# Kernel tuning notes

Hardware: AMD Instinct MI355X
Metric: run time of the kernel (lower is better)

Reference implementation:

```python
"""Hybrid chunk-causal streaming-encoder block (Hymba-style parallel head groups).

Each layer:
  1. RMSNorm -> one combined input projection whose columns are split between
     mixer A (multi-scale causal pooling, 4 channel groups, windows 2/4/8/16)
     and mixer B (chunked spatial-gating unit, 8 head groups with 128x128
     block lower-triangular position-mixing matrices), outputs concatenated
     over head groups -> one output projection -> residual add.
  2. RMSNorm -> 4-head cross-attention into 256 memory tokens -> residual add.
  3. RMSNorm -> dense SwiGLU FFN -> residual add.
Final RMSNorm.

Inputs:  x (BATCH, SEQ, D_MODEL), mem (BATCH, 256, D_MODEL), per-layer weights
         stacked with a leading DEPTH axis.
Output:  (BATCH, SEQ, D_MODEL)
"""
import jax, jax.numpy as jnp
from jax import lax

D_MODEL = 2048
BATCH = 4
SEQ = 4096
DEPTH = 1

CHUNK = 64
N_MEM = 256
EPS = 1e-6
D_MIX = D_MODEL
D_POOL = D_MIX // 2
POOL_WINDOWS = (2, 4, 8, 16)
N_POOL_GROUPS = len(POOL_WINDOWS)
POOL_GROUP_DIM = D_POOL // N_POOL_GROUPS
D_SGU = D_MIX - D_POOL
SGU_BLOCK = 128
N_SGU_HEADS = 8
SGU_HEAD_DIM = D_SGU // N_SGU_HEADS
D_IN = D_POOL + 2 * D_SGU
N_XATTN_HEADS = 4
XATTN_HEAD_DIM = D_MODEL // N_XATTN_HEADS
D_FF = ((8 * D_MODEL // 3 + 255) // 256) * 256


def rmsnorm(x, g):
    x32 = x.astype(jnp.float32)
    y = x32 * lax.rsqrt(jnp.mean(x32 * x32, axis=-1, keepdims=True) + EPS)
    return (y * g.astype(jnp.float32)).astype(x.dtype)


def multiscale_pool(a, pool_w, pool_scale):
    """Mixer A. a: (B, S, D_POOL) -> (B, S, D_POOL).
    Group g: trailing mean over POOL_WINDOWS[g] positions (cumulative-sum form,
    divided by the number of available positions) minus the token itself,
    then a per-group linear map and a per-channel scale."""
    B, S, _ = a.shape
    a32 = a.astype(jnp.float32)
    csum = jnp.cumsum(a32, axis=1)
    pos = jnp.arange(1, S + 1, dtype=jnp.float32)[None, :, None]
    outs = []
    for g, w in enumerate(POOL_WINDOWS):
        sl = slice(g * POOL_GROUP_DIM, (g + 1) * POOL_GROUP_DIM)
        c = csum[..., sl]
        prev = jnp.pad(c, ((0, 0), (w, 0), (0, 0)))[:, :S]
        mean = (c - prev) / jnp.minimum(pos, float(w))
        outs.append(mean - a32[..., sl])
    p = jnp.stack(outs, axis=2).astype(a.dtype)
    y = jnp.einsum('bsgc,gcd->bsgd', p, pool_w)
    return y.reshape(B, S, D_POOL) * pool_scale


def spatial_gating(uv, sgu_norm_g, w_spatial, b_spatial):
    """Mixer B. uv: (B, S, 2*D_SGU) -> (B, S, D_SGU).
    u * (W_s v + b) with W_s a 128x128 position-mixing matrix per head group,
    masked block lower-triangular over CHUNK-sized blocks (chunk-causal)."""
    B, S, _ = uv.shape
    u, v = uv[..., :D_SGU], uv[..., D_SGU:]
    v = rmsnorm(v, sgu_norm_g)
    v = v.reshape(B, S // SGU_BLOCK, SGU_BLOCK, N_SGU_HEADS, SGU_HEAD_DIM)
    t = jnp.arange(SGU_BLOCK)
    mask = (t[None, :] // CHUNK) <= (t[:, None] // CHUNK)
    ws = jnp.where(mask[None], w_spatial, 0.0)
    mixed = jnp.einsum('hts,bnshc->bnthc', ws, v)
    mixed = mixed + b_spatial.T[None, None, :, :, None]
    return u * mixed.reshape(B, S, D_SGU)


def memory_cross_attention(h, m, w_q, w_k, w_v, w_o):
    """h: (B, S, D), m: (B, N_MEM, D) -> (B, S, D)."""
    B, S, _ = h.shape
    M = m.shape[1]
    q = (h @ w_q).reshape(B, S, N_XATTN_HEADS, XATTN_HEAD_DIM)
    k = (m @ w_k).reshape(B, M, N_XATTN_HEADS, XATTN_HEAD_DIM)
    v = (m @ w_v).reshape(B, M, N_XATTN_HEADS, XATTN_HEAD_DIM)
    s = jnp.einsum('bshd,bmhd->bhsm', q, k).astype(jnp.float32) * (XATTN_HEAD_DIM ** -0.5)
    p = jax.nn.softmax(s, axis=-1).astype(v.dtype)
    o = jnp.einsum('bhsm,bmhd->bshd', p, v).reshape(B, S, D_MODEL)
    return o @ w_o


def swiglu(h, w_gate, w_up, w_down):
    return (jax.nn.silu(h @ w_gate) * (h @ w_up)) @ w_down


def setup_inputs(seed: int = 0) -> dict:
    key = jax.random.key(seed)
    ks = jax.random.split(key, 24)
    L = DEPTH
    f32 = jnp.float32

    def nrm(k, shape, scale):
        return jax.random.normal(k, shape, f32) * scale

    def gain(k, shape):
        return 1.0 + 0.02 * jax.random.normal(k, shape, f32)

    return {
        "x": jax.random.normal(ks[0], (BATCH, SEQ, D_MODEL), f32),
        "mem": jax.random.normal(ks[1], (BATCH, N_MEM, D_MODEL), f32),
        "norm_mix_g": gain(ks[2], (L, D_MODEL)),
        "w_in": nrm(ks[3], (L, D_MODEL, D_IN), D_MODEL ** -0.5),
        "pool_w": nrm(ks[4], (L, N_POOL_GROUPS, POOL_GROUP_DIM, POOL_GROUP_DIM), POOL_GROUP_DIM ** -0.5),
        "pool_scale": 1.0 + 0.1 * jax.random.normal(ks[5], (L, D_POOL), f32),
        "sgu_norm_g": gain(ks[6], (L, D_SGU)),
        "w_spatial": nrm(ks[7], (L, N_SGU_HEADS, SGU_BLOCK, SGU_BLOCK), SGU_BLOCK ** -0.5),
        "b_spatial": 1.0 + 0.1 * jax.random.normal(ks[8], (L, N_SGU_HEADS, SGU_BLOCK), f32),
        "w_out": nrm(ks[9], (L, D_MIX, D_MODEL), D_MIX ** -0.5),
        "norm_xattn_g": gain(ks[10], (L, D_MODEL)),
        "norm_mem_g": gain(ks[11], (L, D_MODEL)),
        "w_q": nrm(ks[12], (L, D_MODEL, D_MODEL), D_MODEL ** -0.5),
        "w_k": nrm(ks[13], (L, D_MODEL, D_MODEL), D_MODEL ** -0.5),
        "w_v": nrm(ks[14], (L, D_MODEL, D_MODEL), D_MODEL ** -0.5),
        "w_o": nrm(ks[15], (L, D_MODEL, D_MODEL), D_MODEL ** -0.5),
        "norm_ffn_g": gain(ks[16], (L, D_MODEL)),
        "w_gate": nrm(ks[17], (L, D_MODEL, D_FF), D_MODEL ** -0.5),
        "w_up": nrm(ks[18], (L, D_MODEL, D_FF), D_MODEL ** -0.5),
        "w_down": nrm(ks[19], (L, D_FF, D_MODEL), D_FF ** -0.5),
        "final_norm_g": gain(ks[20], (D_MODEL,)),
    }


def reference(x, mem, norm_mix_g, w_in, pool_w, pool_scale, sgu_norm_g, w_spatial,
              b_spatial, w_out, norm_xattn_g, norm_mem_g, w_q, w_k, w_v, w_o,
              norm_ffn_g, w_gate, w_up, w_down, final_norm_g):
    for l in range(DEPTH):
        h = rmsnorm(x, norm_mix_g[l])
        proj = h @ w_in[l]
        y_pool = multiscale_pool(proj[..., :D_POOL], pool_w[l], pool_scale[l])
        y_sgu = spatial_gating(proj[..., D_POOL:], sgu_norm_g[l], w_spatial[l], b_spatial[l])
        x = x + jnp.concatenate([y_pool, y_sgu], axis=-1) @ w_out[l]
        h = rmsnorm(x, norm_xattn_g[l])
        m = rmsnorm(mem, norm_mem_g[l])
        x = x + memory_cross_attention(h, m, w_q[l], w_k[l], w_v[l], w_o[l])
        h = rmsnorm(x, norm_ffn_g[l])
        x = x + swiglu(h, w_gate[l], w_up[l], w_down[l])
    return rmsnorm(x, final_norm_g)
```

## Files before the change

kernel.hip:

```cpp
#include <hip/hip_runtime.h>
#include <hip/hip_cooperative_groups.h>
#include <cstdio>
#include <cstdint>
namespace cg = cooperative_groups;
namespace pg8 {
#define PG8_LAS __attribute__((address_space(3)))
typedef unsigned short bf16_t;
typedef short bf16x8 __attribute__((ext_vector_type(8)));
typedef float f32x4 __attribute__((ext_vector_type(4)));
typedef unsigned u32x4 __attribute__((ext_vector_type(4)));
constexpr int BM = 256, BK = 64, HALF = 128, HTB = HALF * BK * 2  , STAGE_BYTES = 8 * HTB, NXCD = 8, WGM = 8;

__host__ __device__ __forceinline__ int lds_byte(int r, int c) { const int st = (r >> 4) * 2 + (c >> 5), rr = r & 15, cc = c & 31, ob = rr * 64 + cc * 2; return st * 1024 + (ob ^ (((ob >> 9) & 1) << 5)); }
__host__ __device__ __forceinline__ void stage_rc(int b, int& R, int& C) { const int st = b / 1024, sb = b % 1024, swz = sb ^ (((sb >> 9) & 1) << 5); R = (st >> 1) * 16 + swz / 64; C = (st & 1) * 32 + (swz % 64) / 2; }
__host__ __device__ __forceinline__ int perm32(int rho) { const int n = rho >> 4, i = rho & 15; return 8 * (i >> 2) + 4 * n + (i & 3); }

struct Unit { int pm, pn; };
struct Gemm { const bf16_t* A; const bf16_t* Bt; int M, N, K; };

struct StaticOrder {
    int nM, nN, nwg, G, c;
    __host__ __device__ void init(int M, int N, int G_, int c_) { nM = M / BM; nN = N / BM; nwg = nM * nN; G = G_; c = c_; }
    __host__ __device__ bool next(int i, Unit& u) const {
        const long L = (long)i * G + c; if (L >= nwg) return false;
// ... 8 lines not shown
__device__ __forceinline__ unsigned cvt_pk_bf16(float lo, float hi) { unsigned r; asm volatile("v_cvt_pk_bf16_f32 %0, %1, %2" : "=v"(r) : "v"(lo), "v"(hi)); return r; }
typedef unsigned u32x2 __attribute__((ext_vector_type(2)));
constexpr float RMS_EPS = 1e-6f;

struct EpiPlain {
    static constexpr bool PERM = true, AFTER_DRAIN = false;
    bf16_t* O; int ldc;
    __device__ __forceinline__ void operator()(const f32x4 (&acc)[2][2][4][2], const Unit& u, int wr, int wc, int fr, int fq) const {
        const int row0 = u.pm * BM + wr * 64 + fr, col0 = u.pn * BM + wc * 32 + 8 * fq;
#pragma unroll
        for (int ai = 0; ai < 2; ++ai)
#pragma unroll
            for (int m = 0; m < 4; ++m) { bf16_t* rowp = O + (size_t)(row0 + ai * HALF + m * 16) * ldc + col0;
#pragma unroll
                for (int bj = 0; bj < 2; ++bj) { const f32x4 v0 = acc[ai][bj][m][0], v1 = acc[ai][bj][m][1];
                    u32x4 w; w.x = cvt_pk_bf16(v0[0], v0[1]); w.y = cvt_pk_bf16(v0[2], v0[3]); w.z = cvt_pk_bf16(v1[0], v1[1]); w.w = cvt_pk_bf16(v1[2], v1[3]);
                    *(u32x4*)(rowp + bj * HALF) = w; } }
    }
};
struct EpiRowScale {
    static constexpr bool PERM = true, AFTER_DRAIN = false;
    bf16_t* O; int ldc; const float* SS; float inv_n;
    __device__ __forceinline__ void operator()(const f32x4 (&acc)[2][2][4][2], const Unit& u, int wr, int wc, int fr, int fq) const {
        const int row0 = u.pm * BM + wr * 64 + fr, col0 = u.pn * BM + wc * 32 + 8 * fq;
#pragma unroll
        for (int ai = 0; ai < 2; ++ai)
#pragma unroll
            for (int m = 0; m < 4; ++m) { const int row = row0 + ai * HALF + m * 16; bf16_t* rowp = O + (size_t)row * ldc + col0;
                const float rs = 1.0f / sqrtf(SS[row] * inv_n + RMS_EPS);
#pragma unroll
                for (int bj = 0; bj < 2; ++bj) { const f32x4 v0 = acc[ai][bj][m][0] * rs, v1 = acc[ai][bj][m][1] * rs;
                    u32x4 w; w.x = cvt_pk_bf16(v0[0], v0[1]); w.y = cvt_pk_bf16(v0[2], v0[3]); w.z = cvt_pk_bf16(v1[0], v1[1]); w.w = cvt_pk_bf16(v1[2], v1[3]);
                    *(u32x4*)(rowp + bj * HALF) = w; } }
    }
};
__device__ __forceinline__ float silu_mul(float g, float u) { return g * u * __builtin_amdgcn_rcpf(1.0f + __expf(-g)); }
struct EpiSwiglu {
    static constexpr bool PERM = true, AFTER_DRAIN = false;
    bf16_t* O; int ldc; const float* SS; float inv_n;
    __device__ __forceinline__ void operator()(const f32x4 (&acc)[2][2][4][2], const Unit& u, int wr, int wc, int fr, int fq) const {
        const int row0 = u.pm * BM + wr * 64 + fr, col0 = u.pn * HALF + wc * 32 + 8 * fq;
#pragma unroll
        for (int ai = 0; ai < 2; ++ai)
#pragma unroll
            for (int m = 0; m < 4; ++m) { const int row = row0 + ai * HALF + m * 16;
                const float rs = 1.0f / sqrtf(SS[row] * inv_n + RMS_EPS);
                const f32x4 g0 = acc[ai][0][m][0] * rs, g1 = acc[ai][0][m][1] * rs, u0 = acc[ai][1][m][0] * rs, u1 = acc[ai][1][m][1] * rs;
                u32x4 w;
                w.x = cvt_pk_bf16(silu_mul(g0[0], u0[0]), silu_mul(g0[1], u0[1])); w.y = cvt_pk_bf16(silu_mul(g0[2], u0[2]), silu_mul(g0[3], u0[3]));
                w.z = cvt_pk_bf16(silu_mul(g1[0], u1[0]), silu_mul(g1[1], u1[1])); w.w = cvt_pk_bf16(silu_mul(g1[2], u1[2]), silu_mul(g1[3], u1[3]));
                *(u32x4*)(O + (size_t)row * ldc + col0) = w; }
    }
};
struct EpiResid {
    static constexpr bool PERM = false, AFTER_DRAIN = false;
    const float* res; float* out; bf16_t* xb; float* SS; int ldc;
    __device__ __forceinline__ void operator()(const f32x4 (&acc)[2][2][4][2], const Unit& u, int wr, int wc, int fr, int fq) const {
        const int col0 = u.pn * BM + wc * 32 + 4 * fq;
#pragma unroll
        for (int ai = 0; ai < 2; ++ai)
#pragma unroll
            for (int m = 0; m < 4; ++m) { const int row = u.pm * BM + ai * HALF + wr * 64 + m * 16 + fr; const size_t off = (size_t)row * ldc + col0; float s = 0.f;
#pragma unroll
                for (int bj = 0; bj < 2; ++bj)
#pragma unroll
                    for (int n = 0; n < 2; ++n) { const f32x4 r = *(const f32x4*)(res + off + bj * HALF + n * 16); const f32x4 v = r + acc[ai][bj][m][n];
                        *(f32x4*)(out + off + bj * HALF + n * 16) = v;
                        if (xb) { u32x2 w; w.x = cvt_pk_bf16(v[0], v[1]); w.y = cvt_pk_bf16(v[2], v[3]); *(u32x2*)(xb + off + bj * HALF + n * 16) = w; }
                        s += (v[0] * v[0] + v[1] * v[1]) + (v[2] * v[2] + v[3] * v[3]); }
                if (SS) { s += __shfl_xor(s, 16); s += __shfl_xor(s, 32); if (fq == 0) unsafeAtomicAdd(SS + row, s); }
                asm volatile("" ::: "memory"); }
    }
};
template <class Epi, class Sched, bool ALIGN_EPI = false, bool SP2 = false>
__device__ __forceinline__ void gemm_phase(PG8_LAS unsigned char* lds, const Gemm g, const Sched& S, const Epi& E) {
    int tid_ = threadIdx.x; asm volatile("" : "+v"(tid_));
    const int tid = tid_, wid = __builtin_amdgcn_readfirstlane(tid >> 6), lane = tid & 63, wr = wid >> 2, wc = wid & 3, fr = lane & 15, fq = lane >> 4;
    const int K = g.K, nt = K / BK;
    unsigned voffA[2], voffB[2];
#pragma unroll
    for (int i = 0; i < 2; ++i) { int R, C; stage_rc(tid * 16 + i * 8192, R, C); const int Rb = Epi::PERM ? ((R & ~31) + perm32(R & 31)) : R;
        voffA[i] = (unsigned)(R * K + C) * 2u; voffB[i] = (unsigned)(Rb * K + C) * 2u; }
    const size_t kstep = (size_t)(BK * 2);
    const size_t hstep = (size_t)HALF * K * 2;
    const size_t tstep = 2 * hstep;
    const unsigned ldsw = (unsigned)wid * 1024u;
    const int aoff = lds_byte(wr * 64 + fr, fq * 8), boff = lds_byte(wc * 32 + fr, fq * 8);
#define PG8_SA(b, h) (((b) * 2 + (h)) * HTB)
#define PG8_SB(b, h) ((4 + (b) * 2 + (h)) * HTB)
#define PG8_STAGE(bufoff, gbase, voff) do { _Pragma("unroll") for (int _i = 0; _i < 2; ++_i) \
        __builtin_amdgcn_global_load_lds((const unsigned*)((const char*)(gbase) + (voff)[_i]), (PG8_LAS unsigned*)(lds + (bufoff) + ldsw + _i * 8192), 16, 0, 0); } while (0)
#define PG8_LDA(dst, b, h) do { _Pragma("unroll") for (int m = 0; m < 4; ++m) _Pragma("unroll") for (int k = 0; k < 2; ++k) dst[m][k] = *(const PG8_LAS bf16x8*)(lds + PG8_SA(b, h) + aoff + m * 2048 + k * 1024); } while (0)
#define PG8_LDB(dst, b, h) do { _Pragma("unroll") for (int n = 0; n < 2; ++n) _Pragma("unroll") for (int k = 0; k < 2; ++k) dst[n][k] = *(const PG8_LAS bf16x8*)(lds + PG8_SB(b, h) + boff + n * 2048 + k * 1024); } while (0)
#define PG8_MMA(ai, bj, At, Bt) do { __builtin_amdgcn_s_setprio(1); _Pragma("unroll") for (int m = 0; m < 4; ++m) _Pragma("unroll") for (int n = 0; n < 2; ++n) _Pragma("unroll") for (int k = 0; k < 2; ++k) \
        acc[ai][bj][m][n] = __builtin_amdgcn_mfma_f32_16x16x32_bf16(Bt[n][k], At[m][k], acc[ai][bj][m][n], 0, 0, 0); __builtin_amdgcn_s_setprio(0); } while (0)
#define PG8_WAIT_V(n) asm volatile("s_waitcnt vmcnt(" #n ")" ::: "memory")
#define PG8_WAIT_L(n) asm volatile("s_waitcnt lgkmcnt(" #n ")" ::: "memory")
#define PG8_BAR __builtin_amdgcn_s_barrier()
#define PG8_SCHED __builtin_amdgcn_sched_barrier(0)
    Unit cur, nxt; int ui = 0;
    if (!S.next(0, cur)) return;
    f32x4 acc[2][2][4][2];
#pragma unroll
    for (int a = 0; a < 2; ++a)
#pragma unroll
        for (int b = 0; b < 2; ++b)
#pragma unroll
            for (int m = 0; m < 4; ++m)
#pragma unroll
                for (int n = 0; n < 2; ++n) acc[a][b][m][n] = (f32x4){0.f, 0.f, 0.f, 0.f};
    bf16x8 At[4][2], B0[2][2], B1[2][2];
    const char* cA = (const char*)g.A + (size_t)cur.pm * tstep; const char* cB = (const char*)g.Bt + (size_t)cur.pn * tstep;
    S.a_ready(cur);
    if constexpr (SP2) {
        PG8_STAGE(PG8_SB(0, 0), cB, voffB); PG8_STAGE(PG8_SB(0, 1), cB + hstep, voffB); PG8_STAGE(PG8_SA(0, 0), cA, voffA); PG8_STAGE(PG8_SA(0, 1), cA + hstep, voffA);
        if (wr == 1) PG8_BAR;
        PG8_WAIT_V(2); PG8_BAR;
        PG8_STAGE(PG8_SB(1, 0), cB + kstep, voffB); PG8_STAGE(PG8_SA(1, 0), cA + kstep, voffA); PG8_STAGE(PG8_SB(1, 1), cB + hstep + kstep, voffB);
        PG8_WAIT_V(6); PG8_BAR;
    } else {
        PG8_STAGE(PG8_SB(0, 0), cB, voffB); PG8_STAGE(PG8_SA(0, 0), cA, voffA); PG8_STAGE(PG8_SB(0, 1), cB + hstep, voffB); PG8_STAGE(PG8_SA(0, 1), cA + hstep, voffA);
        if (wr == 1) PG8_BAR;
        PG8_WAIT_V(4); PG8_BAR;
// ... 23 lines not shown
            PG8_WAIT_L(8); PG8_BAR; PG8_WAIT_L(0); PG8_MMA(0, 0, At, B0); PG8_BAR; PG8_SCHED;
            PG8_LDB(B1, 0, 1); PG8_STAGE(PG8_SB(0, 0), b2, voffB);
            PG8_BAR; PG8_WAIT_L(0); PG8_MMA(0, 1, At, B1); PG8_BAR;
            PG8_LDA(At, 0, 1); PG8_STAGE(PG8_SA(0, 0), a2, voffA);
            PG8_BAR; PG8_WAIT_L(0); PG8_MMA(1, 0, At, B0); PG8_BAR; PG8_SCHED;
            PG8_STAGE(PG8_SB(0, 1), b2 + hstep, voffB);
            PG8_WAIT_V(6); PG8_BAR; PG8_MMA(1, 1, At, B1); PG8_BAR;
            PG8_LDB(B0, 1, 0); PG8_SCHED; PG8_LDA(At, 1, 0); PG8_STAGE(PG8_SA(0, 1), a2 + hstep, voffA);
            PG8_WAIT_L(8); PG8_BAR; PG8_WAIT_L(0); PG8_MMA(0, 0, At, B0); PG8_BAR; PG8_SCHED;
            PG8_LDB(B1, 1, 1); PG8_STAGE(PG8_SB(1, 0), b3, voffB);
            PG8_BAR; PG8_WAIT_L(0); PG8_MMA(0, 1, At, B1); PG8_BAR;
            PG8_LDA(At, 1, 1); PG8_STAGE(PG8_SA(1, 0), a3, voffA);
            PG8_BAR; PG8_WAIT_L(0); PG8_MMA(1, 0, At, B0); PG8_BAR; PG8_SCHED;
            PG8_STAGE(PG8_SB(1, 1), b3 + hstep, voffB);
            PG8_WAIT_V(6); PG8_BAR; PG8_MMA(1, 1, At, B1); PG8_BAR;
            }
        }
        if constexpr (ALIGN_EPI) { if (wr == 0) PG8_BAR; }
        if constexpr (!Epi::AFTER_DRAIN) { E(acc, cur, wr, wc, fr, fq); S.done(cur); }
        if (!has_next) break;
#pragma unroll
        for (int a = 0; a < 2; ++a)
#pragma unroll
            for (int b = 0; b < 2; ++b)
#pragma unroll
                for (int m = 0; m < 4; ++m)
#pragma unroll
                    for (int n = 0; n < 2; ++n) acc[a][b][m][n] = (f32x4){0.f, 0.f, 0.f, 0.f};
        cur = nxt; cA = nA; cB = nB; ++ui;
        if constexpr (ALIGN_EPI) { if (wr == 1) PG8_BAR; }
    }
    PG8_WAIT_V(0);
    if constexpr (!ALIGN_EPI) { if (wr == 0) PG8_BAR; }
    PG8_BAR;
    if constexpr (Epi::AFTER_DRAIN) { E.fused(acc, cur, wr, wc, fr, fq, lds, wid, lane); S.done(cur); }
#undef PG8_SA
#undef PG8_SB
#undef PG8_STAGE
#undef PG8_LDA
#undef PG8_LDB
#undef PG8_MMA
#undef PG8_WAIT_V
#undef PG8_WAIT_L
#undef PG8_BAR
#undef PG8_SCHED
}
}
#define LAS __attribute__((address_space(3)))
using pg8::bf16_t; using pg8::bf16x8; using pg8::f32x4; using pg8::u32x4; using pg8::u32x2; using pg8::cvt_pk_bf16; using pg8::RMS_EPS;
constexpr int BATCH = 4, SEQ = 4096, D = 2048, M = BATCH * SEQ, NMEM = 256, MM = BATCH * NMEM, DFF = 5632, DPOOL = 1024, DSGU = 1024;
constexpr int NWAVES = 8, NTHR = NWAVES * 64;
constexpr int LDS_BYTES = 147456;
constexpr size_t MiB = 1u << 20;
constexpr size_t WS_SS1 = 0, WS_SS2 = 65536, WS_BAR = 131072, WS_ZERO_BYTES = 262144;
constexpr size_t WS_WIN = 1 * MiB, WS_WOUT = 13 * MiB, WS_WQ = 21 * MiB, WS_WK = 29 * MiB, WS_WV = 37 * MiB, WS_WO = 45 * MiB, WS_WGU = 53 * MiB, WS_WD = 97 * MiB;
constexpr size_t WS_PW = 119 * MiB, WS_WSP = 119 * MiB + 512 * 1024;
constexpr size_t WS_MN = 120 * MiB, WS_KB = 124 * MiB, WS_VTM = 128 * MiB;
constexpr size_t WS_XB = 132 * MiB;
constexpr size_t WS_HG = 196 * MiB;
constexpr size_t WS_PAU = 196 * MiB, WS_Q = 196 * MiB, WS_VT = 260 * MiB, WS_Y = 292 * MiB, WS_O = 292 * MiB;
constexpr size_t WS_END = 372 * MiB;

__device__ __forceinline__ float bf_lo(unsigned w) { return __uint_as_float(w << 16); }
__device__ __forceinline__ float bf_hi(unsigned w) { return __uint_as_float(w & 0xffff0000u); }
__device__ __forceinline__ float wave_sum(float v) {
#pragma unroll
    for (int o = 1; o < 64; o <<= 1) v += __shfl_xor(v, o);
    return v;
}
#define LDS_WAIT() asm volatile("s_waitcnt lgkmcnt(0)" ::: "memory")
#define MFMA16(a, b, c) __builtin_amdgcn_mfma_f32_16x16x32_bf16((a), (b), (c), 0, 0, 0)

#define XB_TMO      128
#define XB_XCNT(j)  (256  + 64 * (j))
#define XB_XSUB(j)  (1280 + 64 * (j))
#define XB_XGEN(j)  (2304 + 64 * (j))
#define XB_TOP      3328
#define XB_TOPGEN   3392
#define XCD_BAR_WORDS 3456
#define XB_SPIN_CAP (1u << 18)

__device__ __forceinline__ unsigned xb_ld(unsigned* p)              { return __hip_atomic_load(p, __ATOMIC_RELAXED, __HIP_MEMORY_SCOPE_AGENT); }
__device__ __forceinline__ unsigned xb_add(unsigned* p, unsigned v) { return __hip_atomic_fetch_add(p, v, __ATOMIC_RELAXED, __HIP_MEMORY_SCOPE_AGENT); }
__device__ __forceinline__ unsigned xb_xcc_id() { return (unsigned)__builtin_amdgcn_s_getreg((3 << 11) | 20) & 0xFu; }
#define XB_SPIN(cond, bar) do { unsigned _sp = 0; while (cond) { __builtin_amdgcn_s_sleep(1); \
    if ((++_sp & 255u) == 0u) { if (xb_ld(&(bar)[XB_TMO])) break; if (_sp > XB_SPIN_CAP) { atomicAdd(&(bar)[XB_TMO], 1u); break; } } } } while (0)

struct XcdBarrier {
    unsigned* bar; unsigned x;
    volatile LAS unsigned* st;
};

__device__ __forceinline__ XcdBarrier xcd_barrier_post(unsigned* bar, volatile LAS unsigned* st) {
    XcdBarrier b; b.bar = bar; b.x = xb_xcc_id(); b.st = st;
    if (threadIdx.x == 0) (void)xb_add(&bar[XB_XCNT(b.x)], 1u);
    return b;
}
__device__ __forceinline__ void xcd_barrier_complete(unsigned* bar, unsigned x, unsigned& nloc, unsigned& nx) {
    const unsigned G = gridDim.x * gridDim.y * gridDim.z;
    unsigned sum, cnt, mine, sp = 0u;
    for (;;) {
        sum = 0u; cnt = 0u; mine = 0u;
#pragma unroll
        for (unsigned j = 0; j < 16; ++j) { const unsigned c = xb_ld(&bar[XB_XCNT(j)]); sum += c; cnt += (c > 0u) ? 1u : 0u; mine = (j == x) ? c : mine; }
        if (sum == G) break;
        __builtin_amdgcn_s_sleep(1);
        if ((++sp & 255u) == 0u) { if (xb_ld(&bar[XB_TMO])) break; if (sp > XB_SPIN_CAP) { atomicAdd(&bar[XB_TMO], 1u); break; } }
// ... 4 lines not shown
__device__ __forceinline__ void xcd_barrier(const XcdBarrier& b) {
    asm volatile("s_waitcnt vmcnt(0)" ::: "memory");
    __syncthreads();
    if (threadIdx.x == 0) {
        unsigned* bar = b.bar;
        __builtin_amdgcn_s_waitcnt(0);
        unsigned nloc = b.st[0], nx = b.st[1];
        if (nloc == 0u) { xcd_barrier_complete(bar, b.x, nloc, nx); b.st[0] = nloc; b.st[1] = nx; }
        const unsigned old = xb_add(&bar[XB_XSUB(b.x)], 1u);
        const unsigned gen = old / nloc;
        if (old + 1u == (gen + 1u) * nloc) {
            __builtin_amdgcn_fence(__ATOMIC_RELEASE, "agent");
            asm volatile("s_waitcnt vmcnt(0)" ::: "memory");
            const unsigned og = xb_add(&bar[XB_TOP], 1u);
            const unsigned tg = og / nx;
            if (og + 1u == (tg + 1u) * nx) xb_add(&bar[XB_TOPGEN], 1u);
            else XB_SPIN(xb_ld(&bar[XB_TOPGEN]) == tg, bar);
            __builtin_amdgcn_fence(__ATOMIC_ACQUIRE, "agent");
            xb_add(&bar[XB_XGEN(b.x)], 1u);
            asm volatile("s_waitcnt vmcnt(0)" ::: "memory");
        } else {
            XB_SPIN(xb_ld(&bar[XB_XGEN(b.x)]) == gen, bar);
            __builtin_amdgcn_fence(__ATOMIC_ACQUIRE, "agent");
            asm volatile("s_waitcnt vmcnt(0)" ::: "memory");
        }
    }
    __syncthreads();
}

__device__ __forceinline__ void tr_item(const float* W, int ldw, int k0, int n0, bf16_t* WT, int ldt, int orow0, const float* kgain, const float* nscale, LAS float* scr, int lane) {
#pragma unroll 4
    for (int i = 0; i < 16; ++i) { const int kk = 4 * i + (lane >> 4), nn = (lane & 15) * 4;
        f32x4 v = *(const f32x4*)(W + (size_t)(k0 + kk) * ldw + n0 + nn);
        if (kgain) v = v * kgain[k0 + kk];
        LAS float* s = scr + kk * 65 + nn; s[0] = v[0]; s[1] = v[1]; s[2] = v[2]; s[3] = v[3]; }
    LDS_WAIT();
    const int c = lane & 7;
#pragma unroll
    for (int j = 0; j < 8; ++j) { const int n = (lane >> 3) + 8 * j; const LAS float* s = scr + (8 * c) * 65 + n;
        const float sc = nscale ? nscale[n] : 1.0f;
        u32x4 o; o.x = cvt_pk_bf16(s[0 * 65] * sc, s[1 * 65] * sc); o.y = cvt_pk_bf16(s[2 * 65] * sc, s[3 * 65] * sc); o.z = cvt_pk_bf16(s[4 * 65] * sc, s[5 * 65] * sc); o.w = cvt_pk_bf16(s[6 * 65] * sc, s[7 * 65] * sc);
        *(u32x4*)(WT + (size_t)(orow0 + n) * ldt + k0 + 8 * c) = o; }
    LDS_WAIT();
}
__device__ __forceinline__ void norm_row_bf16(const float* xrow, const float* g, bf16_t* orow, int lane) {
    const f32x4* xr = (const f32x4*)xrow + lane; f32x4 v[8]; float s = 0.f;
#pragma unroll
    for (int j = 0; j < 8; ++j) { v[j] = xr[64 * j]; s += (v[j][0] * v[j][0] + v[j][1] * v[j][1]) + (v[j][2] * v[j][2] + v[j][3] * v[j][3]); }
    const float rstd = 1.0f / sqrtf(wave_sum(s) * (1.0f / D) + RMS_EPS);
    const f32x4* gr = (const f32x4*)g + lane; u32x2* o = (u32x2*)orow + lane;
#pragma unroll
    for (int j = 0; j < 8; ++j) { const f32x4 gg = gr[64 * j]; const f32x4 y = v[j] * rstd * gg; u32x2 w; w.x = cvt_pk_bf16(y[0], y[1]); w.y = cvt_pk_bf16(y[2], y[3]); o[64 * j] = w; }
}
__device__ __forceinline__ void norm_row_f32(float* xrow, const float* g, int lane) {
    f32x4* xr = (f32x4*)xrow + lane; f32x4 v[8]; float s = 0.f;
#pragma unroll
    for (int j = 0; j < 8; ++j) { v[j] = xr[64 * j]; s += (v[j][0] * v[j][0] + v[j][1] * v[j][1]) + (v[j][2] * v[j][2] + v[j][3] * v[j][3]); }
    const float rstd = 1.0f / sqrtf(wave_sum(s) * (1.0f / D) + RMS_EPS);
    const f32x4* gr = (const f32x4*)g + lane;
#pragma unroll
    for (int j = 0; j < 8; ++j) { const f32x4 gg = gr[64 * j]; xr[64 * j] = v[j] * rstd * gg; }
}

__device__ __forceinline__ void sgu_unit(LAS unsigned char* lds, int nb, const bf16_t* VT, const bf16_t* PAU, bf16_t* Y, const bf16_t* WSb, const float* sg, const float* bsp, int tid) {
    asm volatile("" : "+v"(tid));
    const int lane = tid & 63, wave = tid >> 6, fr = lane & 15, fq = lane >> 4;
    const int T0 = nb * 128;
    LAS float* red = (LAS float*)lds;
    LAS float* rstd = (LAS float*)(lds + 4096);
    LAS unsigned char* Bb = lds + 8192;
    {
        const int tg = tid & 15, rl = tid >> 4;
        float s[8];
#pragma unroll
        for (int e = 0; e < 8; ++e) s[e] = 0.f;
#pragma unroll 4
        for (int i = 0; i < 32; ++i) { const int c = rl + 32 * i; const u32x4 w = *(const u32x4*)(VT + (size_t)c * M + T0 + tg * 8);
#pragma unroll
            for (int e = 0; e < 4; ++e) { const float lo = bf_lo(w[e]), hi = bf_hi(w[e]); s[2 * e] += lo * lo; s[2 * e + 1] += hi * hi; } }
#pragma unroll
        for (int e = 0; e < 8; ++e) { s[e] += __shfl_xor(s[e], 16); s[e] += __shfl_xor(s[e], 32); }
        if (fq == 0) {
#pragma unroll
            for (int e = 0; e < 8; ++e) red[wave * 128 + tg * 8 + e] = s[e]; }
    }
    __syncthreads();
    if (tid < 128) { float t = 0.f;
#pragma unroll
        for (int w = 0; w < 8; ++w) t += red[w * 128 + tid];
        rstd[tid] = 1.0f / sqrtf(t * (1.0f / DSGU) + RMS_EPS); }
    __syncthreads();
    const int wr = wave >> 1, wc = wave & 1;
    for (int h = 0; h < 8; ++h) {
        LAS unsigned char* B = Bb + (h & 1) * 34816;
#pragma unroll
        for (int i = 0; i < 4; ++i) { const int p = tid + 512 * i, c = p >> 4, sgp = p & 15;
            const u32x4 w = *(const u32x4*)(VT + (size_t)(h * 128 + c) * M + T0 + sgp * 8);
            const float g = sg[h * 128 + c];
            const f32x4 r0 = *(const LAS f32x4*)(rstd + sgp * 8) * g, r1 = *(const LAS f32x4*)(rstd + sgp * 8 + 4) * g;
            u32x4 o; o.x = cvt_pk_bf16(bf_lo(w.x) * r0[0], bf_hi(w.x) * r0[1]); o.y = cvt_pk_bf16(bf_lo(w.y) * r0[2], bf_hi(w.y) * r0[3]);
            o.z = cvt_pk_bf16(bf_lo(w.z) * r1[0], bf_hi(w.z) * r1[1]); o.w = cvt_pk_bf16(bf_lo(w.w) * r1[2], bf_hi(w.w) * r1[3]);
            *(LAS u32x4*)(B + c * 272 + sgp * 16) = o; }
        __syncthreads();
        f32x4 acc[2][4];
#pragma unroll
        for (int m = 0; m < 2; ++m)
#pragma unroll
            for (int n = 0; n < 4; ++n) acc[m][n] = (f32x4){0.f, 0.f, 0.f, 0.f};
#pragma unroll
        for (int ks = 0; ks < 4; ++ks) { bf16x8 a[2], b[4];
#pragma unroll
            for (int m = 0; m < 2; ++m) a[m] = *(const bf16x8*)(WSb + (size_t)((h * 128 + wr * 32 + m * 16 + fr) * 128 + ks * 32 + fq * 8));
#pragma unroll
            for (int n = 0; n < 4; ++n) b[n] = *(const LAS bf16x8*)(B + (wc * 64 + n * 16 + fr) * 272 + (ks * 32 + fq * 8) * 2);
// ... 80 lines not shown
    for (int ks = 0; ks < 16; ++ks) { bf16x8 a[2], bb[8];
#pragma unroll
        for (int m = 0; m < 2; ++m) a[m] = *(const bf16x8*)(qp + (size_t)m * 16 * D + ks * 32);
#pragma unroll
        for (int n = 0; n < 8; ++n) bb[n] = *(const bf16x8*)(kp + (size_t)n * 16 * D + ks * 32);
#pragma unroll
        for (int m = 0; m < 2; ++m)
#pragma unroll
            for (int n = 0; n < 8; ++n) acc[m][n] = MFMA16(bb[n], a[m], acc[m][n]); }
    const float sc = 0.044194173824159216f;
#pragma unroll
    for (int m = 0; m < 2; ++m) { float v = -3.0e38f;
#pragma unroll
        for (int n = 0; n < 8; ++n) { acc[m][n] = acc[m][n] * sc; v = fmaxf(v, fmaxf(fmaxf(acc[m][n][0], acc[m][n][1]), fmaxf(acc[m][n][2], acc[m][n][3]))); }
        v = fmaxf(v, __shfl_xor(v, 16)); v = fmaxf(v, __shfl_xor(v, 32));
        if (fq == 0) xm[wc * 128 + wr * 32 + m * 16 + fr] = v; }
    __syncthreads();
#pragma unroll
    for (int m = 0; m < 2; ++m) { const int row = wr * 32 + m * 16 + fr; const float mx = fmaxf(xm[row], xm[128 + row]); float s = 0.f;
#pragma unroll
        for (int n = 0; n < 8; ++n) { const float p0 = __expf(acc[m][n][0] - mx), p1 = __expf(acc[m][n][1] - mx), p2 = __expf(acc[m][n][2] - mx), p3 = __expf(acc[m][n][3] - mx);
            s += (p0 + p1) + (p2 + p3);
            u32x2 o; o.x = cvt_pk_bf16(p0, p1); o.y = cvt_pk_bf16(p2, p3);
            *(LAS u32x2*)(P + row * 528 + (wc * 128 + n * 16 + fq * 4) * 2) = o; }
        s += __shfl_xor(s, 16); s += __shfl_xor(s, 32);
        if (fq == 0) xs[wc * 128 + row] = s; }
    __syncthreads();
    float inv[2];
#pragma unroll
    for (int m = 0; m < 2; ++m) { const int row = wr * 32 + m * 16 + fr; inv[m] = 1.0f / (xs[row] + xs[128 + row]); }
    f32x4 o[2][16];
#pragma unroll
    for (int m = 0; m < 2; ++m)
#pragma unroll
        for (int n = 0; n < 16; ++n) o[m][n] = (f32x4){0.f, 0.f, 0.f, 0.f};
    const bf16_t* vp = VTM + (size_t)(h * 512 + wc * 256 + fr) * MM + b * NMEM + fq * 8;
    for (int ks = 0; ks < 8; ++ks) { bf16x8 a[2];
#pragma unroll
        for (int m = 0; m < 2; ++m) a[m] = *(const LAS bf16x8*)(P + (wr * 32 + m * 16 + fr) * 528 + (ks * 32 + fq * 8) * 2);
#pragma unroll
        for (int n = 0; n < 16; ++n) { const bf16x8 bv = *(const bf16x8*)(vp + (size_t)n * 16 * MM + ks * 32);
#pragma unroll
            for (int m = 0; m < 2; ++m) o[m][n] = MFMA16(bv, a[m], o[m][n]); } }
#pragma unroll
    for (int m = 0; m < 2; ++m) { const size_t rowoff = (size_t)(R0 + wr * 32 + m * 16 + fr) * D + h * 512 + wc * 256 + fq * 4;
#pragma unroll
        for (int n = 0; n < 16; ++n) { const f32x4 v = o[m][n] * inv[m]; u32x2 w; w.x = cvt_pk_bf16(v[0], v[1]); w.y = cvt_pk_bf16(v[2], v[3]); *(u32x2*)(O + rowoff + n * 16) = w; } }
    __syncthreads();
}

#ifndef REP_P0
#define REP_P0 1
#endif
#ifndef REP_P2
#define REP_P2 1
#endif
#ifndef REP_P5
#define REP_P5 1
#endif
#ifndef REP_SYNC
#define REP_SYNC 1
#endif
#ifndef REP_P4
#define REP_P4 1
#endif
struct Args { const float* in[21]; float* out; unsigned char* ws; };
#define GEMM_PHASE(EPI, g, S, E) pg8::gemm_phase<EPI, pg8::StaticOrder, true, true>(lds, g, S, E)
__global__ void __launch_bounds__(NTHR, 2) mk_fwd(Args a) {
    extern __shared__ __attribute__((aligned(16))) unsigned char lds_raw[];
    LAS unsigned char* lds = (LAS unsigned char*)lds_raw;
    cg::grid_group grid = cg::this_grid();
    const int G = gridDim.x, bx = blockIdx.x;
    volatile LAS unsigned* bar_st = (volatile LAS unsigned*)(lds + LDS_BYTES - 64);
    if (threadIdx.x < 2) bar_st[threadIdx.x] = 0u;
    __syncthreads();
    const XcdBarrier xbar = xcd_barrier_post((unsigned*)(a.ws + WS_BAR), bar_st);
#define TID_FRESH() ({ int t_ = threadIdx.x; asm volatile("" : "+v"(t_)); t_; })
    const float *x = a.in[0], *mem = a.in[1], *norm_mix_g = a.in[2], *w_in = a.in[3], *pool_w = a.in[4], *pool_scale = a.in[5], *sgu_norm_g = a.in[6], *w_spatial = a.in[7], *b_spatial = a.in[8],
                *w_out = a.in[9], *norm_xattn_g = a.in[10], *norm_mem_g = a.in[11], *w_q = a.in[12], *w_k = a.in[13], *w_v = a.in[14], *w_o = a.in[15], *norm_ffn_g = a.in[16],
                *w_gate = a.in[17], *w_up = a.in[18], *w_down = a.in[19], *final_norm_g = a.in[20];
    float* out = a.out; unsigned char* ws = a.ws;
    float *SS1 = (float*)(ws + WS_SS1), *SS2 = (float*)(ws + WS_SS2);
    bf16_t *Win_t = (bf16_t*)(ws + WS_WIN), *Wout_t = (bf16_t*)(ws + WS_WOUT), *Wq_t = (bf16_t*)(ws + WS_WQ), *Wk_t = (bf16_t*)(ws + WS_WK), *Wv_t = (bf16_t*)(ws + WS_WV), *Wo_t = (bf16_t*)(ws + WS_WO),
           *Wgu_t = (bf16_t*)(ws + WS_WGU), *Wd_t = (bf16_t*)(ws + WS_WD), *PWt = (bf16_t*)(ws + WS_PW), *WSb = (bf16_t*)(ws + WS_WSP), *MN = (bf16_t*)(ws + WS_MN), *KB = (bf16_t*)(ws + WS_KB),
           *VTM = (bf16_t*)(ws + WS_VTM), *XB = (bf16_t*)(ws + WS_XB), *HG = (bf16_t*)(ws + WS_HG), *PAU = (bf16_t*)(ws + WS_PAU), *Qb = (bf16_t*)(ws + WS_Q), *VT = (bf16_t*)(ws + WS_VT),
           *Yb = (bf16_t*)(ws + WS_Y), *Ob = (bf16_t*)(ws + WS_O);

    for (int rep = 0; rep < REP_P0; ++rep) {
        const int tid = TID_FRESH(), lane = tid & 63, wave = __builtin_amdgcn_readfirstlane(tid >> 6);
        LAS float* scr = (LAS float*)(lds + wave * 16640);
        const int gw = bx * NWAVES + wave, NGW = G * NWAVES;
        constexpr int I_IN = 32 * 48, I_SQ = 32 * 32, I_GU = 32 * 88, I_DN = 88 * 32, I_PW = 4 * 16;
        constexpr int NITEMS = I_IN + 5 * I_SQ + 2 * I_GU + I_DN + I_PW;
        for (int it = gw; it < NITEMS; it += NGW) {
            int r = it;
            if (r < I_IN) { tr_item(w_in, 3072, (r / 48) * 64, (r % 48) * 64, Win_t, D, (r % 48) * 64, nullptr, nullptr, scr, lane); continue; } r -= I_IN;
            if (r < I_SQ) { tr_item(w_out, D, (r / 32) * 64, (r % 32) * 64, Wout_t, D, (r % 32) * 64, nullptr, nullptr, scr, lane); continue; } r -= I_SQ;
            if (r < I_SQ) { tr_item(w_q, D, (r / 32) * 64, (r % 32) * 64, Wq_t, D, (r % 32) * 64, norm_xattn_g, nullptr, scr, lane); continue; } r -= I_SQ;
            if (r < I_SQ) { tr_item(w_k, D, (r / 32) * 64, (r % 32) * 64, Wk_t, D, (r % 32) * 64, nullptr, nullptr, scr, lane); continue; } r -= I_SQ;
            if (r < I_SQ) { tr_item(w_v, D, (r / 32) * 64, (r % 32) * 64, Wv_t, D, (r % 32) * 64, nullptr, nullptr, scr, lane); continue; } r -= I_SQ;
            if (r < I_SQ) { tr_item(w_o, D, (r / 32) * 64, (r % 32) * 64, Wo_t, D, (r % 32) * 64, nullptr, nullptr, scr, lane); continue; } r -= I_SQ;
            if (r < 2 * I_GU) { const int up = r >= I_GU; if (up) r -= I_GU; const int n0 = (r % 88) * 64;
                tr_item(up ? w_up : w_gate, DFF, (r / 88) * 64, n0, Wgu_t, D, (n0 >> 7) * 256 + (n0 & 127) + up * 128, norm_ffn_g, nullptr, scr, lane); continue; } r -= 2 * I_GU;
            if (r < I_DN) { tr_item(w_down, D, (r / 32) * 64, (r % 32) * 64, Wd_t, DFF, (r % 32) * 64, nullptr, nullptr, scr, lane); continue; } r -= I_DN;
            { const int g = r >> 4, q = r & 15; tr_item(pool_w + (size_t)g * 65536, 256, (q >> 2) * 64, (q & 3) * 64, PWt + (size_t)g * 65536, 256, (q & 3) * 64, nullptr, pool_scale + g * 256 + (q & 3) * 64, scr, lane); }
        }
        for (int i = bx * NTHR + tid; i < 8 * 128 * 128 / 4; i += G * NTHR) { const f32x4 v = *((const f32x4*)w_spatial + i); const int s = (i * 4) & 127, t = ((i * 4) >> 7) & 127;
            const bool keep = (s >> 6) <= (t >> 6); u32x2 o; o.x = keep ? cvt_pk_bf16(v[0], v[1]) : 0u; o.y = keep ? cvt_pk_bf16(v[2], v[3]) : 0u; *((u32x2*)WSb + i) = o; }
        for (int i = bx * NTHR + tid; i < M; i += G * NTHR) { SS1[i] = 0.f; SS2[i] = 0.f; }
        for (int m = gw; m < M; m += NGW) norm_row_bf16(x + (size_t)m * D, norm_mix_g, XB + (size_t)m * D, lane);
        for (int m = gw; m < MM; m += NGW) norm_row_bf16(mem + (size_t)m * D, norm_mem_g, MN + (size_t)m * D, lane);
    }
    for (int rep = 0; rep < REP_SYNC; ++rep) grid.sync();
    {
        { pg8::Gemm g{XB, Win_t, M, 2048, D}; pg8::StaticOrder S; S.init(M, 2048, G, bx); pg8::EpiPlain E{PAU, D}; GEMM_PHASE(pg8::EpiPlain, g, S, E); }
        { pg8::Gemm g{Win_t + (size_t)2048 * D, XB, 1024, M, D}; pg8::StaticOrder S; S.init(1024, M, G, bx); pg8::EpiPlain E{VT, M}; GEMM_PHASE(pg8::EpiPlain, g, S, E); }
        { pg8::Gemm g{MN, Wk_t, MM, D, D}; pg8::StaticOrder S; S.init(MM, D, G, bx); pg8::EpiPlain E{KB, D}; GEMM_PHASE(pg8::EpiPlain, g, S, E); }
        { pg8::Gemm g{Wv_t, MN, D, MM, D}; pg8::StaticOrder S; S.init(D, MM, G, (bx + G - 32) % G); pg8::EpiPlain E{VTM, MM}; GEMM_PHASE(pg8::EpiPlain, g, S, E); }
    }
    xcd_barrier(xbar);
    for (int rep = 0; rep < REP_P2; ++rep) for (int u = bx; u < 256; u += G) { if (u & 1) pool_unit(lds, u >> 1, PAU, Yb, PWt, (int)threadIdx.x); else sgu_unit(lds, u >> 1, VT, PAU, Yb, WSb, sgu_norm_g, b_spatial, (int)threadIdx.x); }
    xcd_barrier(xbar);
    { pg8::Gemm g{Yb, Wout_t, M, D, D}; pg8::StaticOrder S; S.init(M, D, G, bx); pg8::EpiResid E{x, out, XB, SS1, D}; GEMM_PHASE(pg8::EpiResid, g, S, E); }
    xcd_barrier(xbar);
    for (int rep = 0; rep < REP_P4; ++rep) { pg8::Gemm g{XB, Wq_t, M, D, D}; pg8::StaticOrder S; S.init(M, D, G, bx); pg8::EpiRowScale E{Qb, D, SS1, 1.0f / D}; GEMM_PHASE(pg8::EpiRowScale, g, S, E); }
    xcd_barrier(xbar);
    for (int rep = 0; rep < REP_P5; ++rep) for (int u = bx; u < 512; u += G) attn_unit(lds, u, Qb, KB, VTM, Ob, (int)threadIdx.x);
    xcd_barrier(xbar);
    { pg8::Gemm g{Ob, Wo_t, M, D, D}; pg8::StaticOrder S; S.init(M, D, G, bx); pg8::EpiResid E{out, out, XB, SS2, D}; GEMM_PHASE(pg8::EpiResid, g, S, E); }
    xcd_barrier(xbar);
    { pg8::Gemm g{XB, Wgu_t, M, 2 * DFF, D}; pg8::StaticOrder S; S.init(M, 2 * DFF, G, bx); pg8::EpiSwiglu E{HG, DFF, SS2, 1.0f / D}; GEMM_PHASE(pg8::EpiSwiglu, g, S, E); }
    xcd_barrier(xbar);
    { pg8::Gemm g{HG, Wd_t, M, D, DFF}; pg8::StaticOrder S; S.init(M, D, G, bx); pg8::EpiResid E{out, out, nullptr, nullptr, D}; GEMM_PHASE(pg8::EpiResid, g, S, E); }
    xcd_barrier(xbar);
    { const int tid = TID_FRESH(), lane = tid & 63, wave = __builtin_amdgcn_readfirstlane(tid >> 6); const int gw = bx * NWAVES + wave, NGW = G * NWAVES; for (int m = gw; m < M; m += NGW) norm_row_f32(out + (size_t)m * D, final_norm_g, lane); }
}

extern "C" void kernel_launch(void* const* d_in, const int* in_sizes, int n_in, void* d_out, int out_size, void* d_ws, size_t ws_size, hipStream_t stream) {
    static int grid = 0;
    if (grid == 0) {
        if (n_in != 21 || in_sizes[0] != M * D || out_size != M * D || ws_size < WS_END) { fprintf(stderr, "kernel_launch: unexpected shapes (n_in %d, in0 %d, out %d, ws %zu); nothing launched\n", n_in, n_in > 0 ? in_sizes[0] : -1, out_size, ws_size); grid = -1; return; }
        int dev = 0, cus = 0, per_cu = 0;
        if (hipGetDevice(&dev) != hipSuccess || hipDeviceGetAttribute(&cus, hipDeviceAttributeMultiprocessorCount, dev) != hipSuccess) { grid = -1; return; }
        if (hipFuncSetAttribute((const void*)mk_fwd, hipFuncAttributeMaxDynamicSharedMemorySize, LDS_BYTES) != hipSuccess) { fprintf(stderr, "kernel_launch: hipFuncSetAttribute failed\n"); grid = -1; return; }
        if (hipOccupancyMaxActiveBlocksPerMultiprocessor(&per_cu, (const void*)mk_fwd, NTHR, LDS_BYTES) != hipSuccess || per_cu < 1) { fprintf(stderr, "kernel_launch: occupancy query says %d blocks per CU\n", per_cu); (void)hipGetLastError(); grid = -1; return; }
        grid = cus * per_cu;
    }
    if (grid < 0) return;
    if (hipMemsetAsync(d_ws, 0, WS_ZERO_BYTES, stream) != hipSuccess) { fprintf(stderr, "kernel_launch: hipMemsetAsync failed\n"); return; }
    Args a{};
    for (int i = 0; i < 21; ++i) a.in[i] = (const float*)d_in[i];
    a.out = (float*)d_out; a.ws = (unsigned char*)d_ws;
    void* args[] = {&a};
    const hipError_t e = hipLaunchCooperativeKernel((const void*)mk_fwd, dim3(grid), dim3(NTHR), args, LDS_BYTES, stream);
    if (e != hipSuccess) fprintf(stderr, "kernel_launch: cooperative launch failed: %s (grid %d)\n", hipGetErrorString(e), grid);
}
```

Measured before the change: 2.054 ms.

## Keep residual stream in bf16 and fuse final-norm sum of squares into down-proj epilogue

Residual epilogues no longer write an fp32 copy of x to the output buffer. The residual now lives only as bf16 in XB, read back as bf16 by later epilogues, and the down-projection epilogue accumulates per-row sums of squares into a new SS3 buffer. The final RMSNorm then reads bf16 XB plus the precomputed SS3 and writes fp32 output once, removing several fp32 read/write passes over the 16Kx2048 activation. In exchange the residual is rounded to bf16 between sublayers, which lowers accuracy. The diff also adds REP_* timing-probe loops, drops the redundant SS zeroing, and switches the residual epilogue to the permuted column layout with 8-wide stores.

```diff
diff --git a/kernel.hip b/kernel.hip
--- a/kernel.hip
+++ b/kernel.hip
@@ -84,23 +84,26 @@
                 *(u32x4*)(O + (size_t)row * ldc + col0) = w; }
     }
 };
-struct EpiResid {
-    static constexpr bool PERM = false, AFTER_DRAIN = false;
-    const float* res; float* out; bf16_t* xb; float* SS; int ldc;
+template <bool RES_F32> struct EpiResid {
+    static constexpr bool PERM = true, AFTER_DRAIN = false;
+    const float* res32; const bf16_t* res16; bf16_t* xb; float* SS; int ldc;
     __device__ __forceinline__ void operator()(const f32x4 (&acc)[2][2][4][2], const Unit& u, int wr, int wc, int fr, int fq) const {
-        const int col0 = u.pn * BM + wc * 32 + 4 * fq;
+        const int col0 = u.pn * BM + wc * 32 + 8 * fq;
 #pragma unroll
         for (int ai = 0; ai < 2; ++ai)
 #pragma unroll
             for (int m = 0; m < 4; ++m) { const int row = u.pm * BM + ai * HALF + wr * 64 + m * 16 + fr; const size_t off = (size_t)row * ldc + col0; float s = 0.f;
 #pragma unroll
-                for (int bj = 0; bj < 2; ++bj)
-#pragma unroll
-                    for (int n = 0; n < 2; ++n) { const f32x4 r = *(const f32x4*)(res + off + bj * HALF + n * 16); const f32x4 v = r + acc[ai][bj][m][n];
-                        *(f32x4*)(out + off + bj * HALF + n * 16) = v;
-                        if (xb) { u32x2 w; w.x = cvt_pk_bf16(v[0], v[1]); w.y = cvt_pk_bf16(v[2], v[3]); *(u32x2*)(xb + off + bj * HALF + n * 16) = w; }
-                        s += (v[0] * v[0] + v[1] * v[1]) + (v[2] * v[2] + v[3] * v[3]); }
-                if (SS) { s += __shfl_xor(s, 16); s += __shfl_xor(s, 32); if (fq == 0) unsafeAtomicAdd(SS + row, s); }
+                for (int bj = 0; bj < 2; ++bj) { f32x4 r0, r1;
+                    if (RES_F32) { r0 = *(const f32x4*)(res32 + off + bj * HALF); r1 = *(const f32x4*)(res32 + off + bj * HALF + 4); }
+                    else { const u32x4 rb = *(const u32x4*)(res16 + off + bj * HALF);
+                        r0 = (f32x4){__uint_as_float(rb.x << 16), __uint_as_float(rb.x & 0xffff0000u), __uint_as_float(rb.y << 16), __uint_as_float(rb.y & 0xffff0000u)};
+                        r1 = (f32x4){__uint_as_float(rb.z << 16), __uint_as_float(rb.z & 0xffff0000u), __uint_as_float(rb.w << 16), __uint_as_float(rb.w & 0xffff0000u)}; }
+                    const f32x4 v0 = r0 + acc[ai][bj][m][0], v1 = r1 + acc[ai][bj][m][1];
+                    u32x4 w; w.x = cvt_pk_bf16(v0[0], v0[1]); w.y = cvt_pk_bf16(v0[2], v0[3]); w.z = cvt_pk_bf16(v1[0], v1[1]); w.w = cvt_pk_bf16(v1[2], v1[3]);
+                    *(u32x4*)(xb + off + bj * HALF) = w;
+                    s += ((v0[0] * v0[0] + v0[1] * v0[1]) + (v0[2] * v0[2] + v0[3] * v0[3])) + ((v1[0] * v1[0] + v1[1] * v1[1]) + (v1[2] * v1[2] + v1[3] * v1[3])); }
+                s += __shfl_xor(s, 16); s += __shfl_xor(s, 32); if (fq == 0) unsafeAtomicAdd(SS + row, s);
                 asm volatile("" ::: "memory"); }
     }
 };
@@ -230,7 +233,7 @@
 constexpr int NWAVES = 8, NTHR = NWAVES * 64;
 constexpr int LDS_BYTES = 147456;
 constexpr size_t MiB = 1u << 20;
-constexpr size_t WS_SS1 = 0, WS_SS2 = 65536, WS_BAR = 131072, WS_ZERO_BYTES = 262144;
+constexpr size_t WS_SS1 = 0, WS_SS2 = 65536, WS_SS3 = 131072, WS_BAR = 196608, WS_ZERO_BYTES = 262144;
 constexpr size_t WS_WIN = 1 * MiB, WS_WOUT = 13 * MiB, WS_WQ = 21 * MiB, WS_WK = 29 * MiB, WS_WV = 37 * MiB, WS_WO = 45 * MiB, WS_WGU = 53 * MiB, WS_WD = 97 * MiB;
 constexpr size_t WS_PW = 119 * MiB, WS_WSP = 119 * MiB + 512 * 1024;
 constexpr size_t WS_MN = 120 * MiB, WS_KB = 124 * MiB, WS_VTM = 128 * MiB;
@@ -341,14 +344,13 @@
 #pragma unroll
     for (int j = 0; j < 8; ++j) { const f32x4 gg = gr[64 * j]; const f32x4 y = v[j] * rstd * gg; u32x2 w; w.x = cvt_pk_bf16(y[0], y[1]); w.y = cvt_pk_bf16(y[2], y[3]); o[64 * j] = w; }
 }
-__device__ __forceinline__ void norm_row_f32(float* xrow, const float* g, int lane) {
-    f32x4* xr = (f32x4*)xrow + lane; f32x4 v[8]; float s = 0.f;
-#pragma unroll
-    for (int j = 0; j < 8; ++j) { v[j] = xr[64 * j]; s += (v[j][0] * v[j][0] + v[j][1] * v[j][1]) + (v[j][2] * v[j][2] + v[j][3] * v[j][3]); }
-    const float rstd = 1.0f / sqrtf(wave_sum(s) * (1.0f / D) + RMS_EPS);
-    const f32x4* gr = (const f32x4*)g + lane;
-#pragma unroll
-    for (int j = 0; j < 8; ++j) { const f32x4 gg = gr[64 * j]; xr[64 * j] = v[j] * rstd * gg; }
+__device__ __forceinline__ void norm_row_out(const bf16_t* xrow, float ss, const float* g, float* orow, int lane) {
+    const float rstd = 1.0f / sqrtf(ss * (1.0f / D) + RMS_EPS);
+#pragma unroll
+    for (int j = 0; j < 4; ++j) { const int c = (lane + 64 * j) * 8; const u32x4 w = *(const u32x4*)(xrow + c);
+        const f32x4 g0 = *(const f32x4*)(g + c), g1 = *(const f32x4*)(g + c + 4);
+        const f32x4 y0 = (f32x4){bf_lo(w.x), bf_hi(w.x), bf_lo(w.y), bf_hi(w.y)} * rstd * g0, y1 = (f32x4){bf_lo(w.z), bf_hi(w.z), bf_lo(w.w), bf_hi(w.w)} * rstd * g1;
+        *(f32x4*)(orow + c) = y0; *(f32x4*)(orow + c + 4) = y1; }
 }
 
 __device__ __forceinline__ void sgu_unit(LAS unsigned char* lds, int nb, const bf16_t* VT, const bf16_t* PAU, bf16_t* Y, const bf16_t* WSb, const float* sg, const float* bsp, int tid) {
@@ -535,6 +537,18 @@
 #ifndef REP_P0
 #define REP_P0 1
 #endif
+#ifndef REP_P0N
+#define REP_P0N 1
+#endif
+#ifndef REP_P1
+#define REP_P1 1
+#endif
+#ifndef REP_P3
+#define REP_P3 1
+#endif
+#ifndef REP_P7
+#define REP_P7 1
+#endif
 #ifndef REP_P2
 #define REP_P2 1
 #endif
@@ -563,20 +577,20 @@
                 *w_out = a.in[9], *norm_xattn_g = a.in[10], *norm_mem_g = a.in[11], *w_q = a.in[12], *w_k = a.in[13], *w_v = a.in[14], *w_o = a.in[15], *norm_ffn_g = a.in[16],
                 *w_gate = a.in[17], *w_up = a.in[18], *w_down = a.in[19], *final_norm_g = a.in[20];
     float* out = a.out; unsigned char* ws = a.ws;
-    float *SS1 = (float*)(ws + WS_SS1), *SS2 = (float*)(ws + WS_SS2);
+    float *SS1 = (float*)(ws + WS_SS1), *SS2 = (float*)(ws + WS_SS2), *SS3 = (float*)(ws + WS_SS3);
     bf16_t *Win_t = (bf16_t*)(ws + WS_WIN), *Wout_t = (bf16_t*)(ws + WS_WOUT), *Wq_t = (bf16_t*)(ws + WS_WQ), *Wk_t = (bf16_t*)(ws + WS_WK), *Wv_t = (bf16_t*)(ws + WS_WV), *Wo_t = (bf16_t*)(ws + WS_WO),
            *Wgu_t = (bf16_t*)(ws + WS_WGU), *Wd_t = (bf16_t*)(ws + WS_WD), *PWt = (bf16_t*)(ws + WS_PW), *WSb = (bf16_t*)(ws + WS_WSP), *MN = (bf16_t*)(ws + WS_MN), *KB = (bf16_t*)(ws + WS_KB),
            *VTM = (bf16_t*)(ws + WS_VTM), *XB = (bf16_t*)(ws + WS_XB), *HG = (bf16_t*)(ws + WS_HG), *PAU = (bf16_t*)(ws + WS_PAU), *Qb = (bf16_t*)(ws + WS_Q), *VT = (bf16_t*)(ws + WS_VT),
            *Yb = (bf16_t*)(ws + WS_Y), *Ob = (bf16_t*)(ws + WS_O);
 
-    for (int rep = 0; rep < REP_P0; ++rep) {
+    {
         const int tid = TID_FRESH(), lane = tid & 63, wave = __builtin_amdgcn_readfirstlane(tid >> 6);
         LAS float* scr = (LAS float*)(lds + wave * 16640);
         const int gw = bx * NWAVES + wave, NGW = G * NWAVES;
         constexpr int I_IN = 32 * 48, I_SQ = 32 * 32, I_GU = 32 * 88, I_DN = 88 * 32, I_PW = 4 * 16;
         constexpr int NITEMS = I_IN + 5 * I_SQ + 2 * I_GU + I_DN + I_PW;
-        for (int it = gw; it < NITEMS; it += NGW) {
-            int r = it;
+        for (int it = gw; it < NITEMS * REP_P0; it += NGW) {
+            int r = it % NITEMS;
             if (r < I_IN) { tr_item(w_in, 3072, (r / 48) * 64, (r % 48) * 64, Win_t, D, (r % 48) * 64, nullptr, nullptr, scr, lane); continue; } r -= I_IN;
             if (r < I_SQ) { tr_item(w_out, D, (r / 32) * 64, (r % 32) * 64, Wout_t, D, (r % 32) * 64, nullptr, nullptr, scr, lane); continue; } r -= I_SQ;
             if (r < I_SQ) { tr_item(w_q, D, (r / 32) * 64, (r % 32) * 64, Wq_t, D, (r % 32) * 64, norm_xattn_g, nullptr, scr, lane); continue; } r -= I_SQ;
@@ -590,33 +604,32 @@
         }
         for (int i = bx * NTHR + tid; i < 8 * 128 * 128 / 4; i += G * NTHR) { const f32x4 v = *((const f32x4*)w_spatial + i); const int s = (i * 4) & 127, t = ((i * 4) >> 7) & 127;
             const bool keep = (s >> 6) <= (t >> 6); u32x2 o; o.x = keep ? cvt_pk_bf16(v[0], v[1]) : 0u; o.y = keep ? cvt_pk_bf16(v[2], v[3]) : 0u; *((u32x2*)WSb + i) = o; }
-        for (int i = bx * NTHR + tid; i < M; i += G * NTHR) { SS1[i] = 0.f; SS2[i] = 0.f; }
-        for (int m = gw; m < M; m += NGW) norm_row_bf16(x + (size_t)m * D, norm_mix_g, XB + (size_t)m * D, lane);
+        for (int mm = gw; mm < M * REP_P0N; mm += NGW) { const int m = mm & (M - 1); norm_row_bf16(x + (size_t)m * D, norm_mix_g, XB + (size_t)m * D, lane); }
         for (int m = gw; m < MM; m += NGW) norm_row_bf16(mem + (size_t)m * D, norm_mem_g, MN + (size_t)m * D, lane);
     }
     for (int rep = 0; rep < REP_SYNC; ++rep) grid.sync();
-    {
+    for (int rep = 0; rep < REP_P1; ++rep) {
         { pg8::Gemm g{XB, Win_t, M, 2048, D}; pg8::StaticOrder S; S.init(M, 2048, G, bx); pg8::EpiPlain E{PAU, D}; GEMM_PHASE(pg8::EpiPlain, g, S, E); }
         { pg8::Gemm g{Win_t + (size_t)2048 * D, XB, 1024, M, D}; pg8::StaticOrder S; S.init(1024, M, G, bx); pg8::EpiPlain E{VT, M}; GEMM_PHASE(pg8::EpiPlain, g, S, E); }
         { pg8::Gemm g{MN, Wk_t, MM, D, D}; pg8::StaticOrder S; S.init(MM, D, G, bx); pg8::EpiPlain E{KB, D}; GEMM_PHASE(pg8::EpiPlain, g, S, E); }
         { pg8::Gemm g{Wv_t, MN, D, MM, D}; pg8::StaticOrder S; S.init(D, MM, G, (bx + G - 32) % G); pg8::EpiPlain E{VTM, MM}; GEMM_PHASE(pg8::EpiPlain, g, S, E); }
     }
     xcd_barrier(xbar);
-    for (int rep = 0; rep < REP_P2; ++rep) for (int u = bx; u < 256; u += G) { if (u & 1) pool_unit(lds, u >> 1, PAU, Yb, PWt, (int)threadIdx.x); else sgu_unit(lds, u >> 1, VT, PAU, Yb, WSb, sgu_norm_g, b_spatial, (int)threadIdx.x); }
-    xcd_barrier(xbar);
-    { pg8::Gemm g{Yb, Wout_t, M, D, D}; pg8::StaticOrder S; S.init(M, D, G, bx); pg8::EpiResid E{x, out, XB, SS1, D}; GEMM_PHASE(pg8::EpiResid, g, S, E); }
+    for (int uu = bx; uu < 256 * REP_P2; uu += G) { const int u = uu & 255; if (u & 1) pool_unit(lds, u >> 1, PAU, Yb, PWt, (int)threadIdx.x); else sgu_unit(lds, u >> 1, VT, PAU, Yb, WSb, sgu_norm_g, b_spatial, (int)threadIdx.x); }
+    xcd_barrier(xbar);
+    for (int rep = 0; rep < REP_P3; ++rep) { pg8::Gemm g{Yb, Wout_t, M, D, D}; pg8::StaticOrder S; S.init(M, D, G, bx); pg8::EpiResid<true> E{x, nullptr, XB, rep ? (float*)(ws + WS_VT) : SS1, D}; GEMM_PHASE(pg8::EpiResid<true>, g, S, E); }
     xcd_barrier(xbar);
     for (int rep = 0; rep < REP_P4; ++rep) { pg8::Gemm g{XB, Wq_t, M, D, D}; pg8::StaticOrder S; S.init(M, D, G, bx); pg8::EpiRowScale E{Qb, D, SS1, 1.0f / D}; GEMM_PHASE(pg8::EpiRowScale, g, S, E); }
     xcd_barrier(xbar);
-    for (int rep = 0; rep < REP_P5; ++rep) for (int u = bx; u < 512; u += G) attn_unit(lds, u, Qb, KB, VTM, Ob, (int)threadIdx.x);
-    xcd_barrier(xbar);
-    { pg8::Gemm g{Ob, Wo_t, M, D, D}; pg8::StaticOrder S; S.init(M, D, G, bx); pg8::EpiResid E{out, out, XB, SS2, D}; GEMM_PHASE(pg8::EpiResid, g, S, E); }
-    xcd_barrier(xbar);
-    { pg8::Gemm g{XB, Wgu_t, M, 2 * DFF, D}; pg8::StaticOrder S; S.init(M, 2 * DFF, G, bx); pg8::EpiSwiglu E{HG, DFF, SS2, 1.0f / D}; GEMM_PHASE(pg8::EpiSwiglu, g, S, E); }
-    xcd_barrier(xbar);
-    { pg8::Gemm g{HG, Wd_t, M, D, DFF}; pg8::StaticOrder S; S.init(M, D, G, bx); pg8::EpiResid E{out, out, nullptr, nullptr, D}; GEMM_PHASE(pg8::EpiResid, g, S, E); }
-    xcd_barrier(xbar);
-    { const int tid = TID_FRESH(), lane = tid & 63, wave = __builtin_amdgcn_readfirstlane(tid >> 6); const int gw = bx * NWAVES + wave, NGW = G * NWAVES; for (int m = gw; m < M; m += NGW) norm_row_f32(out + (size_t)m * D, final_norm_g, lane); }
+    for (int u = bx; u < 512 * REP_P5; u += G) attn_unit(lds, u & 511, Qb, KB, VTM, Ob, (int)threadIdx.x);
+    xcd_barrier(xbar);
+    { pg8::Gemm g{Ob, Wo_t, M, D, D}; pg8::StaticOrder S; S.init(M, D, G, bx); pg8::EpiResid<false> E{nullptr, XB, XB, SS2, D}; GEMM_PHASE(pg8::EpiResid<false>, g, S, E); }
+    xcd_barrier(xbar);
+    for (int rep = 0; rep < REP_P7; ++rep) { pg8::Gemm g{XB, Wgu_t, M, 2 * DFF, D}; pg8::StaticOrder S; S.init(M, 2 * DFF, G, bx); pg8::EpiSwiglu E{HG, DFF, SS2, 1.0f / D}; GEMM_PHASE(pg8::EpiSwiglu, g, S, E); }
+    xcd_barrier(xbar);
+    { pg8::Gemm g{HG, Wd_t, M, D, DFF}; pg8::StaticOrder S; S.init(M, D, G, bx); pg8::EpiResid<false> E{nullptr, XB, XB, SS3, D}; GEMM_PHASE(pg8::EpiResid<false>, g, S, E); }
+    xcd_barrier(xbar);
+    { const int tid = TID_FRESH(), lane = tid & 63, wave = __builtin_amdgcn_readfirstlane(tid >> 6); const int gw = bx * NWAVES + wave, NGW = G * NWAVES; for (int m = gw; m < M; m += NGW) norm_row_out(XB + (size_t)m * D, SS3[m], final_norm_g, out + (size_t)m * D, lane); }
 }
 
 extern "C" void kernel_launch(void* const* d_in, const int* in_sizes, int n_in, void* d_out, int out_size, void* d_ws, size_t ws_size, hipStream_t stream) {
```

Result: faster. 1.885 ms (-8.2%).
